# Kernel optimization log

Hardware: AMD Instinct MI355X
Metric: run time of the kernel (lower is better)

Reference implementation:

```python
import jax, jax.numpy as jnp
from jax import lax
import numpy as np

D_MODEL = 1024
BATCH = 8
SEQ = 2048
DEPTH = 4
DEC_BATCH = 16
DEC_SEQ = 32

CHUNK = 64
N_META = 16
HA = D_MODEL // 128
DK = 128
DV = 128
QK_W = HA * DK
V_W = HA * DV
QKV_W = 2 * QK_W + V_W
LRU_W = D_MODEL
NB = D_MODEL // 128
BW = LRU_W // NB
CONV_W = 4
LRU_C = 8.0
D_FF = ((8 * D_MODEL // 3 + 127) // 128) * 128
EPS = 1e-6

OFF_Z = QKV_W
OFF_BETA = OFF_Z + V_W
OFF_ALPHA = OFF_BETA + HA
OFF_LX = OFF_ALPHA + HA
OFF_LY = OFF_LX + LRU_W
OFF_GA = OFF_LY + LRU_W
OFF_GB = OFF_GA + D_MODEL
IN_COLS = OFF_GB + D_MODEL


def _rmsnorm(x, w):
    xf = x.astype(jnp.float32)
    y = xf * lax.rsqrt(jnp.mean(xf * xf, axis=-1, keepdims=True) + EPS)
    return (y * w.astype(jnp.float32)).astype(x.dtype)


def _l2norm(t):
    return t * lax.rsqrt(jnp.sum(t * t, axis=-1, keepdims=True) + EPS)


def _swiglu(xn, w_gu, w_down):
    gate, up = jnp.split(xn @ w_gu, 2, axis=-1)
    return (jax.nn.silu(gate) * up) @ w_down


def _causal_conv(x, buf, w):
    L = x.shape[1]
    xp = jnp.concatenate([buf.astype(x.dtype), x], axis=1)
    y = xp[:, 0:L] * w[0]
    for j in range(1, CONV_W):
        y = y + xp[:, j:j + L] * w[j]
    return y, xp[:, -(CONV_W - 1):]


def _gated_delta_rule(q, k, v, g, beta, S0, chunk):
    B, H, L, _ = q.shape
    n = L // chunk
    rs = lambda t: t.reshape((B, H, n, chunk) + t.shape[3:])
    q, k, v, g, beta = rs(q), rs(k), rs(v), rs(g), rs(beta)
    g = jnp.cumsum(g, axis=-1)
    tri_incl = jnp.tril(jnp.ones((chunk, chunk), bool))
    tri_strict = jnp.tril(jnp.ones((chunk, chunk), bool), -1)
    diff = g[..., :, None] - g[..., None, :]
    decay = jnp.where(tri_incl, jnp.exp(jnp.where(tri_incl, diff, 0.0)), 0.0)
    k_beta = k * beta[..., None]
    v_beta = v * beta[..., None]
    low = jnp.where(tri_strict, jnp.einsum('bhnid,bhnjd->bhnij', k_beta, k) * decay, 0.0)
    eye = jnp.eye(chunk, dtype=q.dtype)
    T = lax.linalg.triangular_solve(eye + low, jnp.broadcast_to(eye, low.shape),
                                    left_side=True, lower=True)
    u = jnp.einsum('bhnij,bhnjd->bhnid', T, v_beta)
    w = jnp.einsum('bhnij,bhnjd->bhnid', T, k_beta * jnp.exp(g)[..., None])
    a_intra = jnp.where(tri_incl, jnp.einsum('bhnid,bhnjd->bhnij', q, k) * decay, 0.0)
    q_dec = q * jnp.exp(g)[..., None]
    k_dec = k * jnp.exp(g[..., -1:] - g)[..., None]
    g_last = jnp.exp(g[..., -1])

    def step(S, xs):
        u_i, w_i, qd_i, kd_i, a_i, gl_i = xs
        v_new = u_i - jnp.einsum('bhck,bhkv->bhcv', w_i, S)
        o = jnp.einsum('bhck,bhkv->bhcv', qd_i, S) + jnp.einsum('bhij,bhjv->bhiv', a_i, v_new)
        S = S * gl_i[..., None, None] + jnp.einsum('bhck,bhcv->bhkv', kd_i, v_new)
        return S, o

    mv = lambda t: jnp.moveaxis(t, 2, 0)
    S, o = lax.scan(step, S0, (mv(u), mv(w), mv(q_dec), mv(k_dec), mv(a_intra), mv(g_last)))
    o = jnp.moveaxis(o, 0, 2).reshape(B, H, L, v.shape[-1])
    return o, S


def _gated_delta_branch(proj, S0, conv_buf, chunk, conv_w, A_log, dt_bias, out_norm):
    f32 = jnp.float32
    B, L, _ = proj.shape
    qkv, new_buf = _causal_conv(proj[..., :QKV_W], conv_buf, conv_w)
    qkv = jax.nn.silu(qkv.astype(f32))
    q = _l2norm(qkv[..., :QK_W].reshape(B, L, HA, DK)) * (DK ** -0.5)
    k = _l2norm(qkv[..., QK_W:2 * QK_W].reshape(B, L, HA, DK))
    v = qkv[..., 2 * QK_W:].reshape(B, L, HA, DV)
    beta = jax.nn.sigmoid(proj[..., OFF_BETA:OFF_ALPHA].astype(f32))
    g = -jnp.exp(A_log.astype(f32)) * jax.nn.softplus(
        proj[..., OFF_ALPHA:OFF_LX].astype(f32) + dt_bias.astype(f32))
    pad = (-L) % chunk

    def prep(t):
        t = jnp.moveaxis(t, 2, 1)
        return jnp.pad(t, ((0, 0), (0, 0), (pad, 0)) + ((0, 0),) * (t.ndim - 3))

    o, S = _gated_delta_rule(prep(q), prep(k), prep(v), prep(g), prep(beta), S0.astype(f32), chunk)
    o = jnp.moveaxis(o[:, :, pad:], 1, 2)
    z = proj[..., OFF_Z:OFF_BETA].astype(f32).reshape(B, L, HA, DV)
    o = o * lax.rsqrt(jnp.mean(o * o, axis=-1, keepdims=True) + EPS) * out_norm.astype(f32) * jax.nn.silu(z)
    return o.reshape(B, L, V_W).astype(proj.dtype), S, new_buf


def _linear_scan(a, b, h0):
    b = b.at[:, 0].add(a[:, 0] * h0)

    def comb(x, y):
        return x[0] * y[0], y[0] * x[1] + y[1]

    _, h = lax.associative_scan(comb, (a, b), axis=1)
    return h


def _rglru_branch(proj, h0, conv_buf, conv_w, conv_b, w_r, b_r, w_i, b_i, lam):
    f32 = jnp.float32
    B, L, _ = proj.shape
    xc, new_buf = _causal_conv(proj[..., OFF_LX:OFF_LY], conv_buf, conv_w)
    xc = xc.astype(f32) + conv_b.astype(f32)
    xb = xc.reshape(B, L, NB, BW)
    r = jax.nn.sigmoid(jnp.einsum('blnc,ncd->blnd', xb, w_r.astype(f32)).reshape(B, L, LRU_W) + b_r.astype(f32))
    i = jax.nn.sigmoid(jnp.einsum('blnc,ncd->blnd', xb, w_i.astype(f32)).reshape(B, L, LRU_W) + b_i.astype(f32))
    log_a = -LRU_C * r * jax.nn.softplus(-lam.astype(f32))
    a = jnp.exp(log_a)
    mult = jnp.sqrt(-jnp.expm1(2.0 * log_a))
    h = _linear_scan(a, mult * (i * xc), h0.astype(f32))
    y = h * jax.nn.gelu(proj[..., OFF_LY:OFF_GA].astype(f32))
    return y.astype(proj.dtype), h[:, -1], new_buf


def _trunk(x, S_all, cq_all, h_all, cx_all, chunk, weights):
    (ffn1_norm, ffn1_w_gu, ffn1_w_down, mix_norm, w_in, delta_conv_w, delta_A_log, delta_dt_bias,
     delta_out_norm, lru_conv_w, lru_conv_b, lru_w_r, lru_b_r, lru_w_i, lru_b_i, lru_lambda,
     w_branch_a, w_branch_b, w_out, ffn2_norm, ffn2_w_gu, ffn2_w_down) = weights
    new_S, new_cq, new_h, new_cx = [], [], [], []
    for l in range(DEPTH):
        x = x + 0.5 * _swiglu(_rmsnorm(x, ffn1_norm[l]), ffn1_w_gu[l], ffn1_w_down[l])
        proj = _rmsnorm(x, mix_norm[l]) @ w_in[l]
        o_a, S, cq = _gated_delta_branch(proj, S_all[l], cq_all[l], chunk, delta_conv_w[l],
                                         delta_A_log[l], delta_dt_bias[l], delta_out_norm[l])
        o_b, h, cx = _rglru_branch(proj, h_all[l], cx_all[l], lru_conv_w[l], lru_conv_b[l],
                                   lru_w_r[l], lru_b_r[l], lru_w_i[l], lru_b_i[l], lru_lambda[l])
        gate_a = jax.nn.sigmoid(proj[..., OFF_GA:OFF_GB].astype(jnp.float32))
        gate_b = jax.nn.sigmoid(proj[..., OFF_GB:IN_COLS].astype(jnp.float32))
        merged = gate_a * (o_a @ w_branch_a[l]) + gate_b * (o_b @ w_branch_b[l])
        x = x + merged.astype(x.dtype) @ w_out[l]
        x = x + 0.5 * _swiglu(_rmsnorm(x, ffn2_norm[l]), ffn2_w_gu[l], ffn2_w_down[l])
        new_S.append(S)
        new_cq.append(cq)
        new_h.append(h)
        new_cx.append(cx)
    return (x, jnp.stack(new_S).astype(S_all.dtype), jnp.stack(new_cq).astype(cq_all.dtype),
            jnp.stack(new_h).astype(h_all.dtype), jnp.stack(new_cx).astype(cx_all.dtype))


def setup_inputs(seed: int = 0) -> dict:
    key = jax.random.key(seed)
    ks = iter(jax.random.split(key, 32))
    f32 = jnp.float32
    nrm = lambda shape, scale: jax.random.normal(next(ks), shape, f32) * scale
    gain = lambda shape: 1.0 + nrm(shape, 0.02)
    lam_u = jax.random.uniform(next(ks), (DEPTH, LRU_W), f32, 0.9, 0.999)
    dt = jnp.exp(jax.random.uniform(next(ks), (DEPTH, HA), f32, np.log(1e-3), np.log(1e-1)))
    return {
        "x_prompt": nrm((BATCH, SEQ, D_MODEL), 1.0),
        "x_sample": nrm((DEC_BATCH, DEC_SEQ, D_MODEL), 1.0),
        "state_delta_S": nrm((DEPTH, DEC_BATCH, HA, DK, DV), 0.5),
        "state_delta_conv": nrm((DEPTH, DEC_BATCH, CONV_W - 1, QKV_W), 1.0),
        "state_lru_h": nrm((DEPTH, DEC_BATCH, LRU_W), 0.5),
        "state_lru_conv": nrm((DEPTH, DEC_BATCH, CONV_W - 1, LRU_W), 1.0),
        "meta_tokens": nrm((N_META, D_MODEL), 1.0),
        "ffn1_norm": gain((DEPTH, D_MODEL)),
        "ffn1_w_gu": nrm((DEPTH, D_MODEL, 2 * D_FF), D_MODEL ** -0.5),
        "ffn1_w_down": nrm((DEPTH, D_FF, D_MODEL), D_FF ** -0.5),
        "mix_norm": gain((DEPTH, D_MODEL)),
        "w_in": nrm((DEPTH, D_MODEL, IN_COLS), D_MODEL ** -0.5),
        "delta_conv_w": nrm((DEPTH, CONV_W, QKV_W), CONV_W ** -0.5),
        "delta_A_log": jnp.log(jax.random.uniform(next(ks), (DEPTH, HA), f32, 1.0, 16.0)),
        "delta_dt_bias": dt + jnp.log(-jnp.expm1(-dt)),
        "delta_out_norm": gain((DEPTH, DV)),
        "lru_conv_w": nrm((DEPTH, CONV_W, LRU_W), CONV_W ** -0.5),
        "lru_conv_b": nrm((DEPTH, LRU_W), 0.01),
        "lru_w_r": nrm((DEPTH, NB, BW, BW), BW ** -0.5),
        "lru_b_r": nrm((DEPTH, LRU_W), 0.01),
        "lru_w_i": nrm((DEPTH, NB, BW, BW), BW ** -0.5),
        "lru_b_i": nrm((DEPTH, LRU_W), 0.01),
        "lru_lambda": jnp.log(lam_u) - jnp.log1p(-lam_u),
        "w_branch_a": nrm((DEPTH, V_W, D_MODEL), V_W ** -0.5),
        "w_branch_b": nrm((DEPTH, LRU_W, D_MODEL), LRU_W ** -0.5),
        "w_out": nrm((DEPTH, D_MODEL, D_MODEL), D_MODEL ** -0.5),
        "ffn2_norm": gain((DEPTH, D_MODEL)),
        "ffn2_w_gu": nrm((DEPTH, D_MODEL, 2 * D_FF), D_MODEL ** -0.5),
        "ffn2_w_down": nrm((DEPTH, D_FF, D_MODEL), D_FF ** -0.5),
        "final_norm": gain((D_MODEL,)),
    }


def reference(x_prompt, x_sample, state_delta_S, state_delta_conv, state_lru_h, state_lru_conv,
              meta_tokens, ffn1_norm, ffn1_w_gu, ffn1_w_down, mix_norm, w_in, delta_conv_w,
              delta_A_log, delta_dt_bias, delta_out_norm, lru_conv_w, lru_conv_b, lru_w_r, lru_b_r,
              lru_w_i, lru_b_i, lru_lambda, w_branch_a, w_branch_b, w_out, ffn2_norm, ffn2_w_gu,
              ffn2_w_down, final_norm):
    weights = (ffn1_norm, ffn1_w_gu, ffn1_w_down, mix_norm, w_in, delta_conv_w, delta_A_log,
               delta_dt_bias, delta_out_norm, lru_conv_w, lru_conv_b, lru_w_r, lru_b_r, lru_w_i,
               lru_b_i, lru_lambda, w_branch_a, w_branch_b, w_out, ffn2_norm, ffn2_w_gu, ffn2_w_down)
    dt = x_prompt.dtype
    B = x_prompt.shape[0]
    meta = jnp.broadcast_to(meta_tokens.astype(dt)[None], (B, N_META, D_MODEL))
    xp = jnp.concatenate([meta, x_prompt], axis=1)
    xp, p_S, p_cq, p_h, p_cx = _trunk(
        xp,
        jnp.zeros((DEPTH, B, HA, DK, DV), dt),
        jnp.zeros((DEPTH, B, CONV_W - 1, QKV_W), dt),
        jnp.zeros((DEPTH, B, LRU_W), dt),
        jnp.zeros((DEPTH, B, CONV_W - 1, LRU_W), dt),
        CHUNK, weights)
    y_prompt = _rmsnorm(xp, final_norm)[:, N_META:]
    xs, s_S, s_cq, s_h, s_cx = _trunk(x_sample, state_delta_S, state_delta_conv, state_lru_h,
                                      state_lru_conv, x_sample.shape[1], weights)
    y_sample = _rmsnorm(xs, final_norm)
    return (y_prompt, y_sample, p_S, p_cq, p_h, p_cx, s_S, s_cq, s_h, s_cx)
```

## Files before the change

kernel.hip:

```cpp
#include <hip/hip_runtime.h>
#include <hip/hip_cooperative_groups.h>
#include <cstdio>
namespace cg = cooperative_groups;

typedef unsigned short u16;
typedef short bf16x8 __attribute__((ext_vector_type(8)));
typedef float f32x16 __attribute__((ext_vector_type(16)));
typedef unsigned u32x4 __attribute__((ext_vector_type(4)));
typedef __bf16 bf2_t __attribute__((ext_vector_type(2)));
typedef float f2_t __attribute__((ext_vector_type(2)));
#define DI __device__ __forceinline__
#define MFMA(a, b, c) __builtin_amdgcn_mfma_f32_32x32x16_bf16((a), (b), (c), 0, 0, 0)

constexpr int T_TOK = 17024;
constexpr int DM = 1024, DFF = 2816, PLD = 6272;
constexpr int NMT = 133;
constexpr int PC_Z = 3072, PC_LX = 4096, PC_LY = 5120, PC_BETA = 6144, PC_ALPHA = 6152;
constexpr int PC_OA = 0, PC_Y = 1024, PC_MRG = 2048;
constexpr int NLT = 536;
constexpr float EPS = 1e-6f;
constexpr int LDS_BYTES = 73744;
constexpr int NITEM = 2240;

constexpr size_t WB_GU1 = 0, WB_DN1 = 5767168, WB_WIN = 8650752, WB_WG = 15073280, WB_BA = 17170432, WB_BB = 18219008,
                 WB_WO = 19267584, WB_GU2 = 20316160, WB_DN2 = 26083328, WB_WR = 28966912, WB_WI = 29097984;
constexpr size_t X_OFF = 0, XB_OFF = 69730304, SSQ_OFF = 104595456, W_OFF = 105684992, P_OFF = 164143104,
                 QD_OFF = 377692160, WW_OFF = 414392320, KD_OFF = 451092480, UT_OFF = 487792640, A_OFF = 524492800,
                 GL_OFF = 542842880, BAR_OFF = 542851840, AG_OFF = 542868224, WS_NEED = 542868224 + 4390912;
constexpr size_t O_YP = 0, O_YS = 16777216, O_PS = 17301504, O_PCQ = 21495808, O_PH = 21790720, O_PCX = 21823488,
                 O_SS = 21921792, O_SCQ = 30310400, O_SH = 30900224, O_SCX = 30965760;

struct Params {
  const float* in[30];
  float* out;
  char* ws;
};

DI unsigned pk2(float a, float b) { f2_t v = {a, b}; bf2_t r = __builtin_convertvector(v, bf2_t); return __builtin_bit_cast(unsigned, r); }
DI u16 f2bf(float x) { __bf16 b = (__bf16)x; return __builtin_bit_cast(u16, b); }
DI float bf2f(u16 v) { return __uint_as_float(((unsigned)v) << 16); }
DI float4 ld_bf4(const u16* p) {
  uint2 v = *(const uint2*)p;
  return make_float4(__uint_as_float(v.x << 16), __uint_as_float(v.x & 0xffff0000u), __uint_as_float(v.y << 16), __uint_as_float(v.y & 0xffff0000u));
}
DI void st_bf4(u16* p, float a, float b, float c, float d) { uint2 v; v.x = pk2(a, b); v.y = pk2(c, d); *(uint2*)p = v; }
DI float sigmoid_(float x) { return 1.f / (1.f + __expf(-x)); }
DI float silu_(float x) { return x / (1.f + __expf(-x)); }
DI float softplus_(float x) { return fmaxf(x, 0.f) + log1pf(__expf(-fabsf(x))); }
DI float gelu_tanh_(float x) { float u = 0.7978845608028654f * (x + 0.044715f * x * x * x); return 0.5f * x * (1.f + tanhf(u)); }
DI int otid() { int t = threadIdx.x; asm volatile("" : "+v"(t)); return t; }
DI int crow(int reg, int h) { return (reg & 3) + 8 * (reg >> 2) + 4 * h; }
DI bf16x8 ldsfrag(const char* base, int off) { return *(const bf16x8*)(base + off); }
DI int sw128(int row, int ch) { return row * 128 + ((ch ^ ((row >> 1) & 7)) << 4); }
DI int sw256(int row, int ch) { return row * 256 + ((ch ^ (row & 15)) << 4); }
template <int S> DI bf16x8 pack8(const f32x16& x) {
  u32x4 u;
  u[0] = pk2(x[8 * S + 0], x[8 * S + 1]); u[1] = pk2(x[8 * S + 2], x[8 * S + 3]);
  u[2] = pk2(x[8 * S + 4], x[8 * S + 5]); u[3] = pk2(x[8 * S + 6], x[8 * S + 7]);
  return __builtin_bit_cast(bf16x8, u);
}
DI void zero16(f32x16& a) {
#pragma unroll
  for (int i = 0; i < 16; ++i) a[i] = 0.f;
}
DI float row_rs(const float* ssq, int row) {
  const float4* q = (const float4*)(ssq + (size_t)row * 16);
  float4 a = q[0], b = q[1], c = q[2], d = q[3];
  float s = (a.x + a.y + a.z + a.w) + (b.x + b.y + b.z + b.w) + (c.x + c.y + c.z + c.w) + (d.x + d.y + d.z + d.w);
  return rsqrtf(s * (1.f / 1024.f) + EPS);
}

typedef __attribute__((address_space(3))) unsigned lds_u32;
DI void stage_tile(const u16* __restrict__ g, int ld, char* lds, int tid) {
#pragma unroll
  for (int i = 0; i < 4; ++i) {
    const int pos = tid + 256 * i, row = pos >> 3, ch = (pos & 7) ^ ((row >> 1) & 7);
    __builtin_amdgcn_global_load_lds((const unsigned*)(g + (size_t)row * ld + ch * 8), (lds_u32*)(lds + pos * 16), 16, 0, 0);
  }
}
DI void gemm_core(const u16* __restrict__ A, int lda, const u16* __restrict__ Bt, int ldb, int K, char* smem, f32x16 (&acc)[2][2]) {
  const int tid = otid(), lane = tid & 63, wid = tid >> 6, wm = wid >> 1, wn = wid & 1;
  const int lr = lane & 31, lh = lane >> 5;
#pragma unroll
  for (int i = 0; i < 2; ++i)
#pragma unroll
    for (int j = 0; j < 2; ++j) zero16(acc[i][j]);
  __syncthreads();
  stage_tile(A, lda, smem, tid);
  stage_tile(Bt, ldb, smem + 16384, tid);
  const int nk = K >> 6;
  for (int kt = 0; kt < nk; ++kt) {
    const char* sa = smem + (kt & 1) * 32768;
    const char* sb = sa + 16384;
    asm volatile("s_waitcnt vmcnt(0)" ::: "memory");
    __syncthreads();
    if (kt + 1 < nk) {
      char* da = smem + ((kt + 1) & 1) * 32768;
      stage_tile(A + (kt + 1) * 64, lda, da, tid);
      stage_tile(Bt + (kt + 1) * 64, ldb, da + 16384, tid);
    }
#pragma unroll
    for (int ks = 0; ks < 4; ++ks) {
      bf16x8 a0 = ldsfrag(sa, sw128(64 * wm + lr, 2 * ks + lh));
      bf16x8 a1 = ldsfrag(sa, sw128(64 * wm + 32 + lr, 2 * ks + lh));
      bf16x8 b0 = ldsfrag(sb, sw128(64 * wn + lr, 2 * ks + lh));
      bf16x8 b1 = ldsfrag(sb, sw128(64 * wn + 32 + lr, 2 * ks + lh));
      acc[0][0] = MFMA(b0, a0, acc[0][0]);
      acc[0][1] = MFMA(b1, a0, acc[0][1]);
      acc[1][0] = MFMA(b0, a1, acc[1][0]);
      acc[1][1] = MFMA(b1, a1, acc[1][1]);
    }
  }
}

DI bool tile_of(int it, int NT, int& mt, int& nt) {
  const int G = gridDim.x, b = blockIdx.x;
  const int rb = ((G & 7) == 0) ? ((b & 7) * (G >> 3) + (b >> 3)) : b;
  const int L = it * G + rb;
  if (L >= NMT * NT) return false;
  const int nig = 8 * NT, gid = L / nig, fm = gid * 8, gsz = (NMT - fm) < 8 ? (NMT - fm) : 8, w = L - gid * nig;
  mt = fm + (w % gsz); nt = w / gsz;
  return true;
}
DI int num_rounds(int NT) { return (NMT * NT + gridDim.x - 1) / gridDim.x; }

enum { EPI_GU = 0, EPI_DOWN = 1, EPI_WIN = 2 };

template <int EPI>
DI void gemm_phase(const Params& p, const u16* A, int lda, const u16* Bt, int ldb, int K, int NT, float f, char* smem) {
  float* x = (float*)(p.ws + X_OFF);
  u16* xb = (u16*)(p.ws + XB_OFF);
  float* ssq = (float*)(p.ws + SSQ_OFF);
  u16* P = (u16*)(p.ws + P_OFF);
  const int tid_ = otid(), lane = tid_ & 63, wid = tid_ >> 6, wm = wid >> 1, wn = wid & 1, lr = lane & 31, lh = lane >> 5;
  const int nr = num_rounds(NT);
  for (int it = 0; it < nr; ++it) {
    int mt, nt;
    if (!tile_of(it, NT, mt, nt)) break;
    f32x16 acc[2][2];
    gemm_core(A + (size_t)(mt * 128) * lda, lda, Bt + (size_t)(nt * 128) * ldb, ldb, K, smem, acc);
#pragma unroll
    for (int mi = 0; mi < 2; ++mi) {
      const int row = mt * 128 + 64 * wm + 32 * mi + lr;
      if (EPI == EPI_GU) {
        const float rs = row_rs(ssq, row);
        u16* hrow = P + (size_t)row * DFF + 32 * (2 * nt + wn) + 4 * lh;
#pragma unroll
        for (int b = 0; b < 4; ++b) {
          float hv[4];
#pragma unroll
          for (int r = 0; r < 4; ++r) { float g = acc[mi][0][4 * b + r] * rs, u = acc[mi][1][4 * b + r] * rs; hv[r] = silu_(g) * u; }
          st_bf4(hrow + 8 * b, hv[0], hv[1], hv[2], hv[3]);
        }
      } else if (EPI == EPI_WIN) {
        const float rs = row_rs(ssq, row);
#pragma unroll
        for (int ni = 0; ni < 2; ++ni)
#pragma unroll
          for (int b = 0; b < 4; ++b) {
            const int col = nt * 128 + 64 * wn + 32 * ni + 8 * b + 4 * lh;
            st_bf4(P + (size_t)row * PLD + col, acc[mi][ni][4 * b] * rs, acc[mi][ni][4 * b + 1] * rs, acc[mi][ni][4 * b + 2] * rs, acc[mi][ni][4 * b + 3] * rs);
          }
      } else {
        float ss = 0.f;
        float4 xo[2][4];
#pragma unroll
        for (int ni = 0; ni < 2; ++ni)
#pragma unroll
          for (int b = 0; b < 4; ++b) xo[ni][b] = *(const float4*)(x + (size_t)row * DM + nt * 128 + 64 * wn + 32 * ni + 8 * b + 4 * lh);
#pragma unroll
        for (int ni = 0; ni < 2; ++ni)
#pragma unroll
          for (int b = 0; b < 4; ++b) {
            const int col = nt * 128 + 64 * wn + 32 * ni + 8 * b + 4 * lh;
            float4 v = xo[ni][b];
            v.x += f * acc[mi][ni][4 * b]; v.y += f * acc[mi][ni][4 * b + 1]; v.z += f * acc[mi][ni][4 * b + 2]; v.w += f * acc[mi][ni][4 * b + 3];
            *(float4*)(x + (size_t)row * DM + col) = v;
            st_bf4(xb + (size_t)row * DM + col, v.x, v.y, v.z, v.w);
            ss += v.x * v.x + v.y * v.y + v.z * v.z + v.w * v.w;
          }
        ss += __shfl_xor(ss, 32);
        if (lh == 0) ssq[(size_t)row * 16 + 2 * nt + wn] = ss;
      }
    }
  }
}

DI void merge_phase(const Params& p, char* smem) {
  const u16* xb = (const u16*)(p.ws + XB_OFF);
  const float* ssq = (const float*)(p.ws + SSQ_OFF);
  u16* P = (u16*)(p.ws + P_OFF);
  const u16* W = (const u16*)(p.ws + W_OFF);
  const int tid_ = otid(), lane = tid_ & 63, wid = tid_ >> 6, wm = wid >> 1, wn = wid & 1, lr = lane & 31, lh = lane >> 5;
  const int nr = num_rounds(8);
  for (int it = 0; it < nr; ++it) {
    int mt, nt;
    if (!tile_of(it, 8, mt, nt)) break;
    for (int pass = 0; pass < 2; ++pass) {
      f32x16 acc[2][2];
      unsigned Gp[2][2][8];
      gemm_core(xb + (size_t)(mt * 128) * DM, DM, W + WB_WG + (size_t)(pass * 1024 + nt * 128) * DM, DM, DM, smem, acc);
#pragma unroll
      for (int mi = 0; mi < 2; ++mi) {
        const float rs = row_rs(ssq, mt * 128 + 64 * wm + 32 * mi + lr);
#pragma unroll
        for (int ni = 0; ni < 2; ++ni)
#pragma unroll
          for (int r = 0; r < 8; ++r) Gp[mi][ni][r] = pk2(sigmoid_(acc[mi][ni][2 * r] * rs), sigmoid_(acc[mi][ni][2 * r + 1] * rs));
      }
      gemm_core(P + (size_t)(mt * 128) * PLD + (pass ? PC_Y : PC_OA), PLD, W + (pass ? WB_BB : WB_BA) + (size_t)(nt * 128) * DM, DM, DM, smem, acc);
#pragma unroll
      for (int mi = 0; mi < 2; ++mi) {
        const int row = mt * 128 + 64 * wm + 32 * mi + lr;
        float4 prev[2][4];
#pragma unroll
        for (int ni = 0; ni < 2; ++ni)
#pragma unroll
          for (int b = 0; b < 4; ++b) {
            prev[ni][b] = make_float4(0.f, 0.f, 0.f, 0.f);
            if (pass) prev[ni][b] = ld_bf4(P + (size_t)row * PLD + PC_MRG + nt * 128 + 64 * wn + 32 * ni + 8 * b + 4 * lh);
          }
#pragma unroll
        for (int ni = 0; ni < 2; ++ni)
#pragma unroll
          for (int b = 0; b < 4; ++b) {
            u16* op = P + (size_t)row * PLD + PC_MRG + nt * 128 + 64 * wn + 32 * ni + 8 * b + 4 * lh;
            const unsigned g0 = Gp[mi][ni][2 * b], g1 = Gp[mi][ni][2 * b + 1];
            st_bf4(op, prev[ni][b].x + __uint_as_float(g0 << 16) * acc[mi][ni][4 * b], prev[ni][b].y + __uint_as_float(g0 & 0xffff0000u) * acc[mi][ni][4 * b + 1],
                   prev[ni][b].z + __uint_as_float(g1 << 16) * acc[mi][ni][4 * b + 2], prev[ni][b].w + __uint_as_float(g1 & 0xffff0000u) * acc[mi][ni][4 * b + 3]);
          }
      }
    }
  }
}

DI void wconv_tile(const Params& p, int l, int t, char* smem) {
  u16* W = (u16*)(p.ws + W_OFF);
  const float* src; const float* fold = nullptr; int ld, K, map = 0; u16* dst; int tn, tk;
  if (t < 7072) {
    int ntk;
    if (t < 1408) { src = p.in[8] + (size_t)l * 1024 * 5632; ld = 5632; K = 1024; fold = p.in[7] + l * 1024; map = 1; dst = W + WB_GU1; }
    else if (t < 2112) { t -= 1408; src = p.in[9] + (size_t)l * 2816 * 1024; ld = 1024; K = 2816; dst = W + WB_DN1; }
    else if (t < 3680) { t -= 2112; src = p.in[11] + (size_t)l * 1024 * 8208; ld = 8208; K = 1024; fold = p.in[10] + l * 1024; map = 2; dst = W + WB_WIN; }
    else if (t < 4192) { t -= 3680; src = p.in[11] + (size_t)l * 1024 * 8208 + 6160; ld = 8208; K = 1024; fold = p.in[10] + l * 1024; dst = W + WB_WG; }
    else if (t < 4448) { t -= 4192; src = p.in[23] + (size_t)l * 1048576; ld = 1024; K = 1024; dst = W + WB_BA; }
    else if (t < 4704) { t -= 4448; src = p.in[24] + (size_t)l * 1048576; ld = 1024; K = 1024; dst = W + WB_BB; }
    else if (t < 4960) { t -= 4704; src = p.in[25] + (size_t)l * 1048576; ld = 1024; K = 1024; dst = W + WB_WO; }
    else if (t < 6368) { t -= 4960; src = p.in[27] + (size_t)l * 1024 * 5632; ld = 5632; K = 1024; fold = p.in[26] + l * 1024; map = 1; dst = W + WB_GU2; }
    else { t -= 6368; src = p.in[28] + (size_t)l * 2816 * 1024; ld = 1024; K = 2816; dst = W + WB_DN2; }
    ntk = K >> 6; tn = t / ntk; tk = t - tn * ntk;
  } else {
    t -= 7072;
    const int mat = t >> 5, n = (t >> 2) & 7;
    src = p.in[mat ? 20 : 18] + (size_t)l * 131072 + n * 16384; ld = 128; K = 128;
    dst = W + (mat ? WB_WI : WB_WR) + n * 16384; tn = (t >> 1) & 1; tk = t & 1;
  }
  u16* tl = (u16*)smem;
  const int tid = otid(), nl = tid & 63, kl = tid >> 6;
  const int np = tn * 64 + nl;
  int sc = np;
  if (map == 1) sc = ((np >> 5) & 1) * 2816 + 32 * (np >> 6) + (np & 31);
  else if (map == 2) sc = np < 4096 ? np : (np < 6144 ? np + 16 : (np < 6152 ? 4096 + (np - 6144) : (np < 6160 ? 4104 + (np - 6152) : -1)));
  __syncthreads();
#pragma unroll
  for (int i = 0; i < 16; ++i) {
    const int k = tk * 64 + kl + 4 * i;
    float v = 0.f;
    if (sc >= 0) { v = src[(size_t)k * ld + sc]; if (fold) v *= fold[k]; }
    tl[nl * 66 + kl + 4 * i] = f2bf(v);
  }
  __syncthreads();
  const int n = tid >> 2, kq = tid & 3;
  const unsigned* rp = (const unsigned*)(tl + n * 66 + 16 * kq);
  uint4 o0, o1;
  o0.x = rp[0]; o0.y = rp[1]; o0.z = rp[2]; o0.w = rp[3]; o1.x = rp[4]; o1.y = rp[5]; o1.z = rp[6]; o1.w = rp[7];
  uint4* dp = (uint4*)(dst + (size_t)(tn * 64 + n) * K + tk * 64 + 16 * kq);
  dp[0] = o0; dp[1] = o1;
}

DI void gather_item(const Params& p, int item, char* smem) {
  float* x = (float*)(p.ws + X_OFF);
  u16* xb = (u16*)(p.ws + XB_OFF);
  float* ssq = (float*)(p.ws + SSQ_OFF);
  float* red = (float*)smem;
  const int tid = otid();
  for (int rr = 0; rr < 8; ++rr) {
    const int row = item * 8 + rr;
// ... 231 lines not shown
    __syncthreads();
    if (wid == 0) {
      f32x16 Mx, D2;
      zero16(Mx); zero16(D2);
#pragma unroll
      for (int ks = 0; ks < 2; ++ks) {
        const bf16x8 xf = *(const bf16x8*)(L21b + lr * 32 + (2 * ks + lh) * 8);
        const bf16x8 yf = *(const bf16x8*)(T11t + lr * 32 + (2 * ks + lh) * 8);
        Mx = MFMA(xf, yf, Mx);
      }
#pragma unroll
      for (int sx = 0; sx < 2; ++sx) {
        const bf16x8 yp = sx ? pack8<1>(Mx) : pack8<0>(Mx);
        const uint2 lo = *(const uint2*)(T22b + lr * 32 + 16 * sx + 4 * lh);
        const uint2 hi = *(const uint2*)(T22b + lr * 32 + 16 * sx + 8 + 4 * lh);
        u32x4 xv; xv[0] = lo.x; xv[1] = lo.y; xv[2] = hi.x; xv[3] = hi.y;
        D2 = MFMA(__builtin_bit_cast(bf16x8, xv), yp, D2);
      }
      const float b1 = sBeta[lr], c1 = b1 * rsqrtf(sNk[lr] + EPS) * __expf(sGc[lr]);
#pragma unroll
      for (int r = 0; r < 16; ++r) {
        const int off = sw128(32 + crow(r, lh), lr >> 3) + (lr & 7) * 2;
        *(u16*)(R1 + off) = f2bf(-D2[r] * c1);
        *(u16*)(R1 + 8192 + off) = f2bf(-D2[r] * b1);
      }
    }
  }
  __syncthreads();
  {
    u16* Wg = (u16*)(p.ws + WW_OFF) + itb * 8192;
    u16* Ug = (u16*)(p.ws + UT_OFF) + itb * 8192;
    f32x16 aw[2], au[2];
    zero16(aw[0]); zero16(aw[1]); zero16(au[0]); zero16(au[1]);
#pragma unroll
    for (int ks = 0; ks < 4; ++ks) {
      const bf16x8 kT = ldsfrag(R2, sw128(32 * wid + lr, 2 * ks + lh));
      const bf16x8 vT = ldsfrag(R0, sw128(32 * wid + lr, 2 * ks + lh));
#pragma unroll
      for (int bb = 0; bb < 2; ++bb) {
        const bf16x8 t1 = ldsfrag(R1, sw128(32 * bb + lr, 2 * ks + lh));
        const bf16x8 t2 = ldsfrag(R1 + 8192, sw128(32 * bb + lr, 2 * ks + lh));
        aw[bb] = MFMA(kT, t1, aw[bb]);
        au[bb] = MFMA(t2, vT, au[bb]);
      }
    }
#pragma unroll
    for (int bb = 0; bb < 2; ++bb)
#pragma unroll
      for (int b = 0; b < 4; ++b) {
        st_bf4(Wg + (32 * bb + lr) * 128 + 32 * wid + 16 * (b >> 1) + 8 * lh + 4 * (b & 1), aw[bb][4 * b], aw[bb][4 * b + 1], aw[bb][4 * b + 2], aw[bb][4 * b + 3]);
        st_bf4(Ug + (32 * wid + lr) * 64 + 32 * bb + 8 * b + 4 * lh, au[bb][4 * b], au[bb][4 * b + 1], au[bb][4 * b + 2], au[bb][4 * b + 3]);
      }
  }
}

DI void delta_seq_item(const Params& p, int l, int item, char* smem) {
  const int stream = item >> 3, h = item & 7;
  const int tid = otid(), lane = tid & 63, wid = tid >> 6, lr = lane & 31, lh = lane >> 5;
  const int dv = 32 * wid + lr;
  u16* P = (u16*)(p.ws + P_OFF);
  f32x16 S[4];
  float* Sout;
  int nchunk, ci0;
  if (stream < 8) {
#pragma unroll
    for (int m = 0; m < 4; ++m) zero16(S[m]);
    Sout = p.out + O_PS + ((size_t)(l * 8 + stream) * 8 + h) * 16384;
    nchunk = 33; ci0 = stream * 33;
  } else {
    const float* S0 = p.in[2] + ((size_t)(l * 16 + (stream - 8)) * 8 + h) * 16384;
    const float* sp = S0 + (4 * lh) * 128 + dv;
#pragma unroll
    for (int m = 0; m < 4; ++m)
#pragma unroll
      for (int b = 0; b < 4; ++b) {
#pragma unroll
        for (int r = 0; r < 4; ++r) S[m][4 * b + r] = sp[r * 128];
        sp += 8 * 128;
        __builtin_amdgcn_sched_barrier(0);
      }
    Sout = p.out + O_SS + ((size_t)(l * 16 + (stream - 8)) * 8 + h) * 16384;
    nchunk = 1; ci0 = 264 + (stream - 8);
  }
  for (int k = 0; k < nchunk; ++k) {
    const int ci = ci0 + k;
    const CI c = chunk_info(ci);
    const size_t it = (size_t)ci * 8 + h;
    const u16* Wg = (const u16*)(p.ws + WW_OFF) + it * 8192;
    const u16* Qg = (const u16*)(p.ws + QD_OFF) + it * 8192;
    const u16* Kg = (const u16*)(p.ws + KD_OFF) + it * 8192;
    const u16* Ag = (const u16*)(p.ws + A_OFF) + it * 4096;
    const u16* Ug = (const u16*)(p.ws + UT_OFF) + it * 8192;
    const float gl = ((const float*)(p.ws + GL_OFF))[it];
    __syncthreads();
#pragma unroll
    for (int ii = 0; ii < 4; ++ii) {
      const int q = tid + 256 * ii;
      *(uint4*)(smem + sw256(q >> 4, q & 15)) = *(const uint4*)(Wg + q * 8);
      *(uint4*)(smem + 16384 + sw256(q >> 4, q & 15)) = *(const uint4*)(Qg + q * 8);
      *(uint4*)(smem + 32768 + sw128(q >> 3, q & 7)) = *(const uint4*)(Kg + q * 8);
    }
#pragma unroll
    for (int ii = 0; ii < 2; ++ii) {
      const int q = tid + 256 * ii;
      *(uint4*)(smem + 49152 + sw128(q >> 3, q & 7)) = *(const uint4*)(Ag + q * 8);
    }
    float4 uv[2][4];
#pragma unroll
    for (int m = 0; m < 2; ++m)
#pragma unroll
      for (int b = 0; b < 4; ++b) uv[m][b] = ld_bf4(Ug + dv * 64 + 32 * m + 8 * b + 4 * lh);
    __syncthreads();
    f32x16 M1[2], M2[2];
    zero16(M1[0]); zero16(M1[1]); zero16(M2[0]); zero16(M2[1]);
#pragma unroll
    for (int mt = 0; mt < 4; ++mt) {
#pragma unroll
      for (int s = 0; s < 2; ++s) {
        const int ks = 2 * mt + s;
        const bf16x8 Sp = s ? pack8<1>(S[mt]) : pack8<0>(S[mt]);
#pragma unroll
        for (int m = 0; m < 2; ++m) {
          const bf16x8 wf = ldsfrag(smem, sw256(32 * m + lr, 2 * ks + lh));
          const bf16x8 qf = ldsfrag(smem + 16384, sw256(32 * m + lr, 2 * ks + lh));
          M1[m] = MFMA(wf, Sp, M1[m]);
          M2[m] = MFMA(qf, Sp, M2[m]);
        }
      }
    }
#pragma unroll
    for (int m = 0; m < 2; ++m)
#pragma unroll
      for (int b = 0; b < 4; ++b) {
        M1[m][4 * b] = uv[m][b].x - M1[m][4 * b]; M1[m][4 * b + 1] = uv[m][b].y - M1[m][4 * b + 1];
        M1[m][4 * b + 2] = uv[m][b].z - M1[m][4 * b + 2]; M1[m][4 * b + 3] = uv[m][b].w - M1[m][4 * b + 3];
      }
    bf16x8 Vp[4];
    Vp[0] = pack8<0>(M1[0]); Vp[1] = pack8<1>(M1[0]); Vp[2] = pack8<0>(M1[1]); Vp[3] = pack8<1>(M1[1]);
#pragma unroll
    for (int m = 0; m < 2; ++m)
#pragma unroll
      for (int kk = 0; kk < 4; ++kk) {
        const bf16x8 af = ldsfrag(smem + 49152, sw128(32 * m + lr, 2 * kk + lh));
        M2[m] = MFMA(af, Vp[kk], M2[m]);
      }
#pragma unroll
    for (int mt = 0; mt < 4; ++mt) {
#pragma unroll
      for (int r = 0; r < 16; ++r) S[mt][r] *= gl;
#pragma unroll
      for (int kk = 0; kk < 4; ++kk) {
        const bf16x8 kf = ldsfrag(smem + 32768, sw128(32 * mt + lr, 2 * kk + lh));
        S[mt] = MFMA(kf, Vp[kk], S[mt]);
      }
    }
    const int et = tid >> 2, eq = tid & 3, epad = 64 - c.nv;
    const bool erow = (et >= epad);
    const size_t erow_off = (size_t)(c.r0 + (erow ? et - epad : 0)) * PLD + h * 128 + 32 * eq;
    uint2 zr[8];
#pragma unroll
    for (int i = 0; i < 8; ++i) zr[i] = *(const uint2*)(P + erow_off + PC_Z + 4 * i);
    __syncthreads();
    float* ot = (float*)smem;
#pragma unroll
    for (int m = 0; m < 2; ++m)
#pragma unroll
      for (int r = 0; r < 16; ++r) ot[(32 * m + crow(r, lh)) * 128 + dv] = M2[m][r];
    __syncthreads();
    {
      float4 v[8];
      float ss = 0.f;
#pragma unroll
      for (int i = 0; i < 8; ++i) { v[i] = *(const float4*)(ot + et * 128 + 32 * eq + 4 * i); ss += v[i].x * v[i].x + v[i].y * v[i].y + v[i].z * v[i].z + v[i].w * v[i].w; }
      ss += __shfl_xor(ss, 1); ss += __shfl_xor(ss, 2);
      const float rs = rsqrtf(ss * (1.f / 128.f) + EPS);
      if (erow) {
        u16* op = P + erow_off + PC_OA;
        const float* nw = p.in[15] + l * 128 + 32 * eq;
#pragma unroll
        for (int i = 0; i < 8; ++i) {
          const float zx = __uint_as_float(zr[i].x << 16), zy = __uint_as_float(zr[i].x & 0xffff0000u), zz = __uint_as_float(zr[i].y << 16), zw = __uint_as_float(zr[i].y & 0xffff0000u);
          const float4 w4 = *(const float4*)(nw + 4 * i);
          st_bf4(op + 4 * i, v[i].x * rs * w4.x * silu_(zx), v[i].y * rs * w4.y * silu_(zy), v[i].z * rs * w4.z * silu_(zz), v[i].w * rs * w4.w * silu_(zw));
        }
      }
    }
  }
  float* so = Sout + (4 * lh) * 128 + dv;
#pragma unroll
  for (int m = 0; m < 4; ++m)
#pragma unroll
    for (int b = 0; b < 4; ++b) {
#pragma unroll
      for (int r = 0; r < 4; ++r) so[r * 128] = S[m][4 * b + r];
      so += 8 * 128;
      __builtin_amdgcn_sched_barrier(0);
    }
}

struct LT { int r0, nv, first, last, stream; };
DI LT lru_tile(int tl) {
  LT t;
  if (tl < 520) { const int s = tl / 65, j = tl - s * 65; t.stream = s; t.first = (j == 0); t.last = (j == 64); t.nv = j ? 32 : 16; t.r0 = s * 2064 + (j ? 16 + 32 * (j - 1) : 0); }
  else { const int s = tl - 520; t.stream = 8 + s; t.first = 1; t.last = 1; t.nv = 32; t.r0 = 16512 + 32 * s; }
  return t;
}
DI void lru_a_item(const Params& p, int l, int item, char* smem) {
  const int tl = item >> 3, n = item & 7;
  const LT T = lru_tile(tl);
  const int tid = otid(), lane = tid & 63, wid = tid >> 6, lr = lane & 31, lh = lane >> 5;
  u16* P = (u16*)(p.ws + P_OFF);
  u16* Ya = (u16*)(p.out + O_YP);
  const u16* W = (const u16*)(p.ws + W_OFF);
  float* AG = (float*)(p.ws + AG_OFF);
  float* raw = (float*)smem; float* xc = (float*)(smem + 18432); char* xcb = smem + 34816;
  const int ch = tid & 127, rp = tid >> 7;
  const int gc = n * 128 + ch;
  const int d = 32 * wid + lr, gd = n * 128 + d;
  float lyv[16];
#pragma unroll
  for (int r = 0; r < 16; ++r) { const int t = crow(r, lh); lyv[r] = (t < T.nv) ? bf2f(P[(size_t)(T.r0 + t) * PLD + PC_LY + gd]) : 0.f; }
  bf16x8 wrf[8], wif[8];
#pragma unroll
  for (int ks = 0; ks < 8; ++ks) {
    wrf[ks] = *(const bf16x8*)(W + WB_WR + n * 16384 + d * 128 + (2 * ks + lh) * 8);
    wif[ks] = *(const bf16x8*)(W + WB_WI + n * 16384 + d * 128 + (2 * ks + lh) * 8);
  }
  const float* cwp = p.in[16] + (size_t)l * 4 * 1024 + gc;
  const float cw0 = cwp[0], cw1 = cwp[1024], cw2 = cwp[2048], cw3 = cwp[3072], cb = p.in[17][l * 1024 + gc];
  const float br = p.in[19][l * 1024 + gd], bi = p.in[21][l * 1024 + gd];
  const float c8 = -8.f * softplus_(-p.in[22][l * 1024 + gd]);
  __syncthreads();
#pragma unroll
  for (int i = 0; i < 18; ++i) {
    const int rr = rp + 2 * i;
    if (rr < 3 + T.nv) {
      float v;
      if (rr >= 3 || !T.first) v = bf2f(P[(size_t)(T.r0 + rr - 3) * PLD + PC_LX + gc]);
      else v = (T.stream >= 8) ? p.in[5][((size_t)(l * 16 + (T.stream - 8)) * 3 + rr) * 1024 + gc] : 0.f;
      raw[rr * 128 + ch] = v;
    }
  }
  __syncthreads();
#pragma unroll 4
  for (int t = rp; t < 32; t += 2) {
    float v = 0.f;
    if (t < T.nv) v = cb + raw[t * 128 + ch] * cw0 + raw[(t + 1) * 128 + ch] * cw1 + raw[(t + 2) * 128 + ch] * cw2 + raw[(t + 3) * 128 + ch] * cw3;
    xc[t * 128 + ch] = v;
    *(u16*)(xcb + sw256(t, ch >> 3) + (ch & 7) * 2) = f2bf(v);
  }
  if (T.last && tid < 128) {
    float* ocx = (T.stream < 8) ? p.out + O_PCX + (size_t)(l * 8 + T.stream) * 3 * 1024 : p.out + O_SCX + (size_t)(l * 16 + (T.stream - 8)) * 3 * 1024;
    ocx[gc] = raw[T.nv * 128 + ch]; ocx[1024 + gc] = raw[(T.nv + 1) * 128 + ch]; ocx[2048 + gc] = raw[(T.nv + 2) * 128 + ch];
  }
  __syncthreads();
  f32x16 aR, aI;
  zero16(aR); zero16(aI);
#pragma unroll
  for (int ks = 0; ks < 8; ++ks) {
    const bf16x8 af = ldsfrag(xcb, sw256(lr, 2 * ks + lh));
    aR = MFMA(af, wrf[ks], aR);
    aI = MFMA(af, wif[ks], aI);
  }
  float av[16], bv[16], hv[16], pv[16];
#pragma unroll
  for (int r = 0; r < 16; ++r) {
    const int t = crow(r, lh);
    const float rr = sigmoid_(aR[r] + br), ig = sigmoid_(aI[r] + bi);
    const float la = c8 * rr;
    const float a = __expf(la), mult = sqrtf(fmaxf(1.f - __expf(2.f * la), 0.f));
// ... 237 lines not shown
```

Baseline: 9.734 ms.

## Prefetch delta chunk operands via async LDS DMA and hoist GEMM epilogue loads

The delta-rule chunk loop now uses global_load_lds DMA with double-issue ordering, so the next chunk's W/Q and K/A tiles are prefetched while the current chunk computes. The output staging buffer is stored as bf16 in its own LDS region instead of reusing the operand area as fp32. In the GEMM phases, row norm scales are loaded before the main loop and the residual x tile is fetched inside the K loop through a hook, to hide those loads. sigmoid, silu and gelu now use a fast reciprocal and an exp-based tanh, which trades a little accuracy for fewer instructions. The bf16 rounding of the staged output before RMSNorm adds some precision loss.

```diff
diff --git a/kernel.hip b/kernel.hip
--- a/kernel.hip
+++ b/kernel.hip
@@ -44,10 +44,10 @@
   return make_float4(__uint_as_float(v.x << 16), __uint_as_float(v.x & 0xffff0000u), __uint_as_float(v.y << 16), __uint_as_float(v.y & 0xffff0000u));
 }
 DI void st_bf4(u16* p, float a, float b, float c, float d) { uint2 v; v.x = pk2(a, b); v.y = pk2(c, d); *(uint2*)p = v; }
-DI float sigmoid_(float x) { return 1.f / (1.f + __expf(-x)); }
-DI float silu_(float x) { return x / (1.f + __expf(-x)); }
+DI float sigmoid_(float x) { return __builtin_amdgcn_rcpf(1.f + __expf(-x)); }
+DI float silu_(float x) { return x * __builtin_amdgcn_rcpf(1.f + __expf(-x)); }
 DI float softplus_(float x) { return fmaxf(x, 0.f) + log1pf(__expf(-fabsf(x))); }
-DI float gelu_tanh_(float x) { float u = 0.7978845608028654f * (x + 0.044715f * x * x * x); return 0.5f * x * (1.f + tanhf(u)); }
+DI float gelu_tanh_(float x) { float u = 0.7978845608028654f * (x + 0.044715f * x * x * x); return x * __builtin_amdgcn_rcpf(1.f + __expf(-2.f * u)); }
 DI int otid() { int t = threadIdx.x; asm volatile("" : "+v"(t)); return t; }
 DI int crow(int reg, int h) { return (reg & 3) + 8 * (reg >> 2) + 4 * h; }
 DI bf16x8 ldsfrag(const char* base, int off) { return *(const bf16x8*)(base + off); }
@@ -78,7 +78,9 @@
     __builtin_amdgcn_global_load_lds((const unsigned*)(g + (size_t)row * ld + ch * 8), (lds_u32*)(lds + pos * 16), 16, 0, 0);
   }
 }
-DI void gemm_core(const u16* __restrict__ A, int lda, const u16* __restrict__ Bt, int ldb, int K, char* smem, f32x16 (&acc)[2][2]) {
+struct NoHook { DI void operator()() const {} };
+template <class Hook = NoHook>
+DI void gemm_core(const u16* __restrict__ A, int lda, const u16* __restrict__ Bt, int ldb, int K, char* smem, f32x16 (&acc)[2][2], Hook hook = Hook()) {
   const int tid = otid(), lane = tid & 63, wid = tid >> 6, wm = wid >> 1, wn = wid & 1;
   const int lr = lane & 31, lh = lane >> 5;
 #pragma unroll
@@ -99,6 +101,7 @@
       stage_tile(A + (kt + 1) * 64, lda, da, tid);
       stage_tile(Bt + (kt + 1) * 64, ldb, da + 16384, tid);
     }
+    if (kt == nk - 2) hook();
 #pragma unroll
     for (int ks = 0; ks < 4; ++ks) {
       bf16x8 a0 = ldsfrag(sa, sw128(64 * wm + lr, 2 * ks + lh));
@@ -138,12 +141,28 @@
     int mt, nt;
     if (!tile_of(it, NT, mt, nt)) break;
     f32x16 acc[2][2];
-    gemm_core(A + (size_t)(mt * 128) * lda, lda, Bt + (size_t)(nt * 128) * ldb, ldb, K, smem, acc);
+    float rsv[2] = {0.f, 0.f};
+    float4 xo[2][2][4];
+    if (EPI != EPI_DOWN) {
+#pragma unroll
+      for (int mi = 0; mi < 2; ++mi) rsv[mi] = row_rs(ssq, mt * 128 + 64 * wm + 32 * mi + lr);
+      gemm_core(A + (size_t)(mt * 128) * lda, lda, Bt + (size_t)(nt * 128) * ldb, ldb, K, smem, acc);
+    } else {
+      const float* xbase = x + (size_t)(mt * 128 + 64 * wm + lr) * DM + nt * 128 + 64 * wn + 4 * lh;
+      gemm_core(A + (size_t)(mt * 128) * lda, lda, Bt + (size_t)(nt * 128) * ldb, ldb, K, smem, acc, [&]() {
+#pragma unroll
+        for (int mi = 0; mi < 2; ++mi)
+#pragma unroll
+          for (int ni = 0; ni < 2; ++ni)
+#pragma unroll
+            for (int b = 0; b < 4; ++b) xo[mi][ni][b] = *(const float4*)(xbase + (size_t)(32 * mi) * DM + 32 * ni + 8 * b);
+      });
+    }
 #pragma unroll
     for (int mi = 0; mi < 2; ++mi) {
       const int row = mt * 128 + 64 * wm + 32 * mi + lr;
       if (EPI == EPI_GU) {
-        const float rs = row_rs(ssq, row);
+        const float rs = rsv[mi];
         u16* hrow = P + (size_t)row * DFF + 32 * (2 * nt + wn) + 4 * lh;
 #pragma unroll
         for (int b = 0; b < 4; ++b) {
@@ -153,7 +172,7 @@
           st_bf4(hrow + 8 * b, hv[0], hv[1], hv[2], hv[3]);
         }
       } else if (EPI == EPI_WIN) {
-        const float rs = row_rs(ssq, row);
+        const float rs = rsv[mi];
 #pragma unroll
         for (int ni = 0; ni < 2; ++ni)
 #pragma unroll
@@ -163,17 +182,12 @@
           }
       } else {
         float ss = 0.f;
-        float4 xo[2][4];
-#pragma unroll
-        for (int ni = 0; ni < 2; ++ni)
-#pragma unroll
-          for (int b = 0; b < 4; ++b) xo[ni][b] = *(const float4*)(x + (size_t)row * DM + nt * 128 + 64 * wn + 32 * ni + 8 * b + 4 * lh);
 #pragma unroll
         for (int ni = 0; ni < 2; ++ni)
 #pragma unroll
           for (int b = 0; b < 4; ++b) {
             const int col = nt * 128 + 64 * wn + 32 * ni + 8 * b + 4 * lh;
-            float4 v = xo[ni][b];
+            float4 v = xo[mi][ni][b];
             v.x += f * acc[mi][ni][4 * b]; v.y += f * acc[mi][ni][4 * b + 1]; v.z += f * acc[mi][ni][4 * b + 2]; v.w += f * acc[mi][ni][4 * b + 3];
             *(float4*)(x + (size_t)row * DM + col) = v;
             st_bf4(xb + (size_t)row * DM + col, v.x, v.y, v.z, v.w);
@@ -199,10 +213,13 @@
     for (int pass = 0; pass < 2; ++pass) {
       f32x16 acc[2][2];
       unsigned Gp[2][2][8];
+      float rsv[2];
+#pragma unroll
+      for (int mi = 0; mi < 2; ++mi) rsv[mi] = row_rs(ssq, mt * 128 + 64 * wm + 32 * mi + lr);
       gemm_core(xb + (size_t)(mt * 128) * DM, DM, W + WB_WG + (size_t)(pass * 1024 + nt * 128) * DM, DM, DM, smem, acc);
 #pragma unroll
       for (int mi = 0; mi < 2; ++mi) {
-        const float rs = row_rs(ssq, mt * 128 + 64 * wm + 32 * mi + lr);
+        const float rs = rsv[mi];
 #pragma unroll
         for (int ni = 0; ni < 2; ++ni)
 #pragma unroll
@@ -600,96 +617,111 @@
     Sout = p.out + O_SS + ((size_t)(l * 16 + (stream - 8)) * 8 + h) * 16384;
     nchunk = 1; ci0 = 264 + (stream - 8);
   }
+  char* sW = smem; char* sQ = smem + 16384; char* sK = smem + 32768; char* sA = smem + 49152; char* sO = smem + 57344;
+#define DMA256(gbase, lbase) { _Pragma("unroll") for (int ii = 0; ii < 4; ++ii) { const int pos = tid + 256 * ii, row = pos >> 4, chn = (pos & 15) ^ (row & 15); \
+    __builtin_amdgcn_global_load_lds((const unsigned*)((gbase) + row * 128 + chn * 8), (lds_u32*)((lbase) + pos * 16), 16, 0, 0); } }
+#define DMA128(gbase, lbase, n) { _Pragma("unroll") for (int ii = 0; ii < (n); ++ii) { const int pos = tid + 256 * ii, row = pos >> 3, chn = (pos & 7) ^ ((row >> 1) & 7); \
+    __builtin_amdgcn_global_load_lds((const unsigned*)((gbase) + row * 64 + chn * 8), (lds_u32*)((lbase) + pos * 16), 16, 0, 0); } }
+  __syncthreads();
+  {
+    const size_t it = (size_t)ci0 * 8 + h;
+    const u16* Wg = (const u16*)(p.ws + WW_OFF) + it * 8192;
+    const u16* Qg = (const u16*)(p.ws + QD_OFF) + it * 8192;
+    DMA256(Wg, sW); DMA256(Qg, sQ);
+  }
+  asm volatile("s_waitcnt vmcnt(0)" ::: "memory");
+  __syncthreads();
   for (int k = 0; k < nchunk; ++k) {
     const int ci = ci0 + k;
     const CI c = chunk_info(ci);
     const size_t it = (size_t)ci * 8 + h;
-    const u16* Wg = (const u16*)(p.ws + WW_OFF) + it * 8192;
-    const u16* Qg = (const u16*)(p.ws + QD_OFF) + it * 8192;
     const u16* Kg = (const u16*)(p.ws + KD_OFF) + it * 8192;
     const u16* Ag = (const u16*)(p.ws + A_OFF) + it * 4096;
     const u16* Ug = (const u16*)(p.ws + UT_OFF) + it * 8192;
     const float gl = ((const float*)(p.ws + GL_OFF))[it];
-    __syncthreads();
-#pragma unroll
-    for (int ii = 0; ii < 4; ++ii) {
-      const int q = tid + 256 * ii;
-      *(uint4*)(smem + sw256(q >> 4, q & 15)) = *(const uint4*)(Wg + q * 8);
-      *(uint4*)(smem + 16384 + sw256(q >> 4, q & 15)) = *(const uint4*)(Qg + q * 8);
-      *(uint4*)(smem + 32768 + sw128(q >> 3, q & 7)) = *(const uint4*)(Kg + q * 8);
-    }
-#pragma unroll
-    for (int ii = 0; ii < 2; ++ii) {
-      const int q = tid + 256 * ii;
-      *(uint4*)(smem + 49152 + sw128(q >> 3, q & 7)) = *(const uint4*)(Ag + q * 8);
-    }
-    float4 uv[2][4];
+    if (k == 0) { DMA128(Kg, sK, 4); DMA128(Ag, sA, 2); }
+    uint2 uvr[2][4];
 #pragma unroll
     for (int m = 0; m < 2; ++m)
 #pragma unroll
-      for (int b = 0; b < 4; ++b) uv[m][b] = ld_bf4(Ug + dv * 64 + 32 * m + 8 * b + 4 * lh);
-    __syncthreads();
+      for (int b = 0; b < 4; ++b) uvr[m][b] = *(const uint2*)(Ug + dv * 64 + 32 * m + 8 * b + 4 * lh);
+    const int et = tid >> 2, eq = tid & 3, epad = 64 - c.nv;
+    const bool erow = (et >= epad);
+    const size_t erow_off = (size_t)(c.r0 + (erow ? et - epad : 0)) * PLD + h * 128 + 32 * eq;
     f32x16 M1[2], M2[2];
     zero16(M1[0]); zero16(M1[1]); zero16(M2[0]); zero16(M2[1]);
 #pragma unroll
     for (int mt = 0; mt < 4; ++mt) {
 #pragma unroll
-      for (int s = 0; s < 2; ++s) {
-        const int ks = 2 * mt + s;
-        const bf16x8 Sp = s ? pack8<1>(S[mt]) : pack8<0>(S[mt]);
+      for (int sx = 0; sx < 2; ++sx) {
+        const int ks = 2 * mt + sx;
+        const bf16x8 Sp = sx ? pack8<1>(S[mt]) : pack8<0>(S[mt]);
 #pragma unroll
         for (int m = 0; m < 2; ++m) {
-          const bf16x8 wf = ldsfrag(smem, sw256(32 * m + lr, 2 * ks + lh));
-          const bf16x8 qf = ldsfrag(smem + 16384, sw256(32 * m + lr, 2 * ks + lh));
+          const bf16x8 wf = ldsfrag(sW, sw256(32 * m + lr, 2 * ks + lh));
+          const bf16x8 qf = ldsfrag(sQ, sw256(32 * m + lr, 2 * ks + lh));
           M1[m] = MFMA(wf, Sp, M1[m]);
           M2[m] = MFMA(qf, Sp, M2[m]);
         }
       }
     }
+    asm volatile("s_waitcnt vmcnt(0)" ::: "memory");
+    __syncthreads();
+    const bool more = (k + 1 < nchunk);
+    if (more) {
+      const u16* Wg = (const u16*)(p.ws + WW_OFF) + (it + 8) * 8192;
+      const u16* Qg = (const u16*)(p.ws + QD_OFF) + (it + 8) * 8192;
+      DMA256(Wg, sW); DMA256(Qg, sQ);
+    }
+    uint2 zr[8];
+#pragma unroll
+    for (int i = 0; i < 8; ++i) zr[i] = *(const uint2*)(P + erow_off + PC_Z + 4 * i);
 #pragma unroll
     for (int m = 0; m < 2; ++m)
 #pragma unroll
       for (int b = 0; b < 4; ++b) {
-        M1[m][4 * b] = uv[m][b].x - M1[m][4 * b]; M1[m][4 * b + 1] = uv[m][b].y - M1[m][4 * b + 1];
-        M1[m][4 * b + 2] = uv[m][b].z - M1[m][4 * b + 2]; M1[m][4 * b + 3] = uv[m][b].w - M1[m][4 * b + 3];
+        const uint2 u2 = uvr[m][b];
+        M1[m][4 * b] = __uint_as_float(u2.x << 16) - M1[m][4 * b]; M1[m][4 * b + 1] = __uint_as_float(u2.x & 0xffff0000u) - M1[m][4 * b + 1];
+        M1[m][4 * b + 2] = __uint_as_float(u2.y << 16) - M1[m][4 * b + 2]; M1[m][4 * b + 3] = __uint_as_float(u2.y & 0xffff0000u) - M1[m][4 * b + 3];
       }
     bf16x8 Vp[4];
     Vp[0] = pack8<0>(M1[0]); Vp[1] = pack8<1>(M1[0]); Vp[2] = pack8<0>(M1[1]); Vp[3] = pack8<1>(M1[1]);
 #pragma unroll
+    for (int mt = 0; mt < 4; ++mt) {
+#pragma unroll
+      for (int r = 0; r < 16; ++r) S[mt][r] *= gl;
+#pragma unroll
+      for (int kk = 0; kk < 4; ++kk) {
+        const bf16x8 kf = ldsfrag(sK, sw128(32 * mt + lr, 2 * kk + lh));
+        S[mt] = MFMA(kf, Vp[kk], S[mt]);
+      }
+    }
+#pragma unroll
     for (int m = 0; m < 2; ++m)
 #pragma unroll
       for (int kk = 0; kk < 4; ++kk) {
-        const bf16x8 af = ldsfrag(smem + 49152, sw128(32 * m + lr, 2 * kk + lh));
+        const bf16x8 af = ldsfrag(sA, sw128(32 * m + lr, 2 * kk + lh));
         M2[m] = MFMA(af, Vp[kk], M2[m]);
       }
 #pragma unroll
-    for (int mt = 0; mt < 4; ++mt) {
-#pragma unroll
-      for (int r = 0; r < 16; ++r) S[mt][r] *= gl;
-#pragma unroll
-      for (int kk = 0; kk < 4; ++kk) {
-        const bf16x8 kf = ldsfrag(smem + 32768, sw128(32 * mt + lr, 2 * kk + lh));
-        S[mt] = MFMA(kf, Vp[kk], S[mt]);
-      }
-    }
-    const int et = tid >> 2, eq = tid & 3, epad = 64 - c.nv;
-    const bool erow = (et >= epad);
-    const size_t erow_off = (size_t)(c.r0 + (erow ? et - epad : 0)) * PLD + h * 128 + 32 * eq;
-    uint2 zr[8];
-#pragma unroll
-    for (int i = 0; i < 8; ++i) zr[i] = *(const uint2*)(P + erow_off + PC_Z + 4 * i);
+    for (int m = 0; m < 2; ++m)
+#pragma unroll
+      for (int r = 0; r < 16; ++r) *(u16*)(sO + (32 * m + crow(r, lh)) * 256 + dv * 2) = f2bf(M2[m][r]);
+    asm volatile("s_waitcnt vmcnt(0)" ::: "memory");
     __syncthreads();
-    float* ot = (float*)smem;
-#pragma unroll
-    for (int m = 0; m < 2; ++m)
-#pragma unroll
-      for (int r = 0; r < 16; ++r) ot[(32 * m + crow(r, lh)) * 128 + dv] = M2[m][r];
-    __syncthreads();
+    if (more) { DMA128(Kg + 8 * 8192, sK, 4); DMA128(Ag + 8 * 4096, sA, 2); }
     {
-      float4 v[8];
+      float ov[32];
       float ss = 0.f;
 #pragma unroll
-      for (int i = 0; i < 8; ++i) { v[i] = *(const float4*)(ot + et * 128 + 32 * eq + 4 * i); ss += v[i].x * v[i].x + v[i].y * v[i].y + v[i].z * v[i].z + v[i].w * v[i].w; }
+      for (int i = 0; i < 4; ++i) {
+        const u32x4 t4 = *(const u32x4*)(sO + et * 256 + 64 * eq + 16 * i);
+#pragma unroll
+        for (int e = 0; e < 4; ++e) {
+          const float a0 = __uint_as_float(t4[e] << 16), a1 = __uint_as_float(t4[e] & 0xffff0000u);
+          ov[8 * i + 2 * e] = a0; ov[8 * i + 2 * e + 1] = a1; ss += a0 * a0 + a1 * a1;
+        }
+      }
       ss += __shfl_xor(ss, 1); ss += __shfl_xor(ss, 2);
       const float rs = rsqrtf(ss * (1.f / 128.f) + EPS);
       if (erow) {
@@ -699,11 +731,13 @@
         for (int i = 0; i < 8; ++i) {
           const float zx = __uint_as_float(zr[i].x << 16), zy = __uint_as_float(zr[i].x & 0xffff0000u), zz = __uint_as_float(zr[i].y << 16), zw = __uint_as_float(zr[i].y & 0xffff0000u);
           const float4 w4 = *(const float4*)(nw + 4 * i);
-          st_bf4(op + 4 * i, v[i].x * rs * w4.x * silu_(zx), v[i].y * rs * w4.y * silu_(zy), v[i].z * rs * w4.z * silu_(zz), v[i].w * rs * w4.w * silu_(zw));
+          st_bf4(op + 4 * i, ov[4 * i] * rs * w4.x * silu_(zx), ov[4 * i + 1] * rs * w4.y * silu_(zy), ov[4 * i + 2] * rs * w4.z * silu_(zz), ov[4 * i + 3] * rs * w4.w * silu_(zw));
         }
       }
     }
   }
+#undef DMA256
+#undef DMA128
   float* so = Sout + (4 * lh) * 128 + dv;
 #pragma unroll
   for (int m = 0; m < 4; ++m)
```

Result: faster. 8.949 ms (-8.1%).
